# Optimization experiments

Measured on AMD Instinct MI355X. Metric: run time of the kernel, lower is better.

## Reference

```python
import jax
import jax.numpy as jnp
from jax import lax
import numpy as np

D_MODEL = 1024
BATCH = 8
SEQ = 4096
DEPTH = 1

GRID_W = 64
CTX_LEN = 256
EPS = 1e-6
MLA_HEADS = 8
MLA_NOPE = 64
MLA_ROPE = 32
MLA_V_HEAD = 64
MLA_Q_LORA = 384
MLA_KV_LORA = 256
MLA_WIDTH = MLA_HEADS * MLA_V_HEAD
MLA_SCALE = (MLA_NOPE + MLA_ROPE) ** -0.5
ROPE_AXIS_DIM = MLA_ROPE // 2
ROPE_THETA = 10000.0
Q_BLOCK = 128
GLA_HEADS = 4
GLA_HEAD_K = 128
GLA_HEAD_V = 128
GLA_KEY = GLA_HEADS * GLA_HEAD_K
GLA_VALUE = GLA_HEADS * GLA_HEAD_V
GLA_QSCALE = GLA_HEAD_K ** -0.5
GATE_RANK = 16
GATE_NORM = 16.0
GLA_CHUNK = 64
D_FF = 2816
CONV_W = 3
IN_SPLITS = (MLA_Q_LORA, MLA_KV_LORA, MLA_ROPE, GLA_KEY, GLA_KEY, GLA_VALUE, GLA_VALUE, 2 * GATE_RANK, 2 * D_MODEL)
IN_COLS = sum(IN_SPLITS)


def rms_norm(x, g):
    xf = x.astype(jnp.float32)
    y = xf * lax.rsqrt(jnp.mean(xf * xf, axis=-1, keepdims=True) + EPS)
    return (y * g.astype(jnp.float32)).astype(x.dtype)


def modulate(h, shift, scale):
    return h * (1 + scale) + shift


def split_columns(z):
    offsets = [int(o) for o in np.cumsum(IN_SPLITS)[:-1]]
    return jnp.split(z, offsets, axis=-1)


def heads(z, n_heads):
    return z.reshape(z.shape[:-1] + (n_heads, z.shape[-1] // n_heads))


def axial_angles(length):
    t = jnp.arange(length, dtype=jnp.int32)
    row = (t // GRID_W).astype(jnp.float32)
    col = (t % GRID_W).astype(jnp.float32)
    inv_freq = ROPE_THETA ** (-jnp.arange(0, ROPE_AXIS_DIM, 2, dtype=jnp.float32) / ROPE_AXIS_DIM)
    return row[:, None] * inv_freq, col[:, None] * inv_freq


def rotate_axis(x, ang):
    x1, x2 = jnp.split(x, 2, axis=-1)
    cos, sin = jnp.cos(ang), jnp.sin(ang)
    return jnp.concatenate([x1 * cos - x2 * sin, x2 * cos + x1 * sin], axis=-1)


def rope_2d(x, ang_row, ang_col):
    xf = x.astype(jnp.float32)
    xr, xc = xf[..., :ROPE_AXIS_DIM], xf[..., ROPE_AXIS_DIM:]
    return jnp.concatenate([rotate_axis(xr, ang_row), rotate_axis(xc, ang_col)], axis=-1).astype(x.dtype)


def mla_queries(q_c, q_norm_g, w_uq):
    q = heads(rms_norm(q_c, q_norm_g) @ w_uq, MLA_HEADS)
    return q[..., :MLA_NOPE], q[..., MLA_NOPE:]


def mla_keys_values(kv_c, kv_norm_g, w_ukv):
    kv = heads(rms_norm(kv_c, kv_norm_g) @ w_ukv, MLA_HEADS)
    return kv[..., :MLA_NOPE], kv[..., MLA_NOPE:]


def attention(q_nope, q_rope, k_nope, k_rope, v):
    b, lq = q_nope.shape[:2]
    nb = lq // Q_BLOCK

    def blocks(z):
        return jnp.moveaxis(z.reshape((b, nb, Q_BLOCK) + z.shape[2:]), 1, 0)

    def one_block(qs):
        qn, qr = qs
        s = jnp.einsum('bqhd,bkhd->bhqk', qn, k_nope) + jnp.einsum('bqhr,bkr->bhqk', qr, k_rope)
        p = jax.nn.softmax(s.astype(jnp.float32) * MLA_SCALE, axis=-1).astype(v.dtype)
        return jnp.einsum('bhqk,bkhd->bqhd', p, v)

    o = lax.map(one_block, (blocks(q_nope), blocks(q_rope)))
    return jnp.moveaxis(o, 0, 1).reshape(b, lq, MLA_WIDTH)


def to_chunks(z):
    b, l, h, d = z.shape
    return z.reshape(b, l // GLA_CHUNK, GLA_CHUNK, h, d).transpose(0, 3, 1, 2, 4)


def from_chunks(z):
    b, h, n, c, d = z.shape
    return z.transpose(0, 2, 3, 1, 4).reshape(b, n * c, h, d)


def chunk_state_terms(kc, vc, b_cum):
    b_last = b_cum[..., -1:, :]
    u = jnp.einsum('bhncd,bhncv->bhndv', kc * jnp.exp(b_last - b_cum), vc)
    decay = jnp.exp(b_last[..., 0, :])
    return decay, u


def scan_states(decay, u, s0):
    def step(s, inp):
        d, du = inp
        return d[..., None] * s + du, s

    s_final, s_in = lax.scan(step, s0, (jnp.moveaxis(decay, 2, 0), jnp.moveaxis(u, 2, 0)))
    return s_final, jnp.moveaxis(s_in, 0, 2)


def gla_direction(q, k, v, g, s0):
    qc, kc, vc = (to_chunks(z.astype(jnp.float32)) for z in (q, k, v))
    b_cum = jnp.cumsum(to_chunks(g), axis=3)
    decay, u = chunk_state_terms(kc, vc, b_cum)
    s_final, s_in = scan_states(decay, u, s0)
    qe = qc * jnp.exp(b_cum)
    mask = jnp.tril(jnp.ones((GLA_CHUNK, GLA_CHUNK), jnp.float32))
    a = jnp.einsum('bhncd,bhnsd->bhncs', qe, kc * jnp.exp(-b_cum)) * mask
    o = jnp.einsum('bhncs,bhnsv->bhncv', a, vc) + jnp.einsum('bhncd,bhndv->bhncv', qe, s_in)
    return from_chunks(o), s_final


def gla_final_state(k, v, g, s0):
    kc, vc = to_chunks(k.astype(jnp.float32)), to_chunks(v.astype(jnp.float32))
    decay, u = chunk_state_terms(kc, vc, jnp.cumsum(to_chunks(g), axis=3))
    s_final, _ = scan_states(decay, u, s0)
    return s_final


def flip(z):
    return jnp.flip(z, axis=1)


def gla_bidirectional(q, k, v, g_f, g_b, s_f, s_b):
    o_f, s_f_out = gla_direction(q, k, v, g_f, s_f)
    o_b, s_b_out = gla_direction(flip(q), flip(k), flip(v), flip(g_b), s_b)
    return o_f + flip(o_b), s_f_out, s_b_out


def gla_inputs(gq, gk, gv, glow, w_decay, b_decay):
    lf, lb = glow[..., :GATE_RANK], glow[..., GATE_RANK:]
    g_f = jax.nn.log_sigmoid((lf @ w_decay[0] + b_decay[0]).astype(jnp.float32)) / GATE_NORM
    g_b = jax.nn.log_sigmoid((lb @ w_decay[1] + b_decay[1]).astype(jnp.float32)) / GATE_NORM
    return (heads(gq, GLA_HEADS) * GLA_QSCALE, heads(gk, GLA_HEADS), heads(gv, GLA_HEADS),
            heads(g_f, GLA_HEADS), heads(g_b, GLA_HEADS))


def gla_branch(o, r, norm_g, w_br):
    y = rms_norm(o, norm_g).reshape(o.shape[0], o.shape[1], GLA_VALUE).astype(r.dtype) * jax.nn.silu(r)
    return y @ w_br


def merge_branches(br_mla, br_gla, gate_logits, w_out):
    g = jax.nn.sigmoid(gate_logits.astype(jnp.float32)).astype(br_mla.dtype)
    g_mla, g_gla = jnp.split(g, 2, axis=-1)
    return (g_mla * br_mla + g_gla * br_gla) @ w_out


def token_mixer(h, hc, w_in, q_norm_g, w_uq, kv_norm_g, w_ukv, w_decay, b_decay, gla_norm_g,
                w_br_mla, w_br_gla, w_out, ang_row, ang_col, update_ctx):
    q_c, kv_c, k_rope, gq, gk, gv, gr, glow, gate_logits = split_columns(h @ w_in)
    q_cc, kv_cc, k_rope_c, gq_c, gk_c, gv_c, gr_c, glow_c, gate_logits_c = split_columns(hc @ w_in)

    k_nope_c, v_c = mla_keys_values(kv_cc, kv_norm_g, w_ukv)
    k_nope, v = mla_keys_values(kv_c, kv_norm_g, w_ukv)
    q_nope, q_rope = mla_queries(q_c, q_norm_g, w_uq)
    q_rope = rope_2d(q_rope, ang_row[:, None, :], ang_col[:, None, :])
    k_rope = rope_2d(k_rope, ang_row, ang_col)
    o_mla = attention(q_nope, q_rope,
                      jnp.concatenate([k_nope, k_nope_c], axis=1),
                      jnp.concatenate([k_rope, k_rope_c], axis=1),
                      jnp.concatenate([v, v_c], axis=1))

    b = h.shape[0]
    s0 = jnp.zeros((b, GLA_HEADS, GLA_HEAD_K, GLA_HEAD_V), jnp.float32)
    qg_c, kg_c, vg_c, gf_c, gb_c = gla_inputs(gq_c, gk_c, gv_c, glow_c, w_decay, b_decay)
    qg, kg, vg, gf, gb = gla_inputs(gq, gk, gv, glow, w_decay, b_decay)
    if update_ctx:
        o_gla_c, s_f, s_b = gla_bidirectional(qg_c, kg_c, vg_c, gf_c, gb_c, s0, s0)
    else:
        s_f = gla_final_state(kg_c, vg_c, gf_c, s0)
        s_b = gla_final_state(flip(kg_c), flip(vg_c), flip(gb_c), s0)
    o_gla, _, _ = gla_bidirectional(qg, kg, vg, gf, gb, s_f, s_b)

    out_lat = merge_branches(o_mla @ w_br_mla, gla_branch(o_gla, gr, gla_norm_g, w_br_gla), gate_logits, w_out)
    out_ctx = None
    if update_ctx:
        q_nope_c, q_rope_c = mla_queries(q_cc, q_norm_g, w_uq)
        o_mla_c = attention(q_nope_c, q_rope_c, k_nope_c, k_rope_c, v_c)
        out_ctx = merge_branches(o_mla_c @ w_br_mla, gla_branch(o_gla_c, gr_c, gla_norm_g, w_br_gla),
                                 gate_logits_c, w_out)
    return out_lat, out_ctx


def depthwise_conv_grid(u, w, bias, rows, cols):
    b, l, ch = u.shape
    grid = u.reshape(b, rows, cols, ch)
    y = lax.conv_general_dilated(grid, w[:, :, None, :].astype(u.dtype), (1, 1), 'SAME',
                                 dimension_numbers=('NHWC', 'HWIO', 'NHWC'), feature_group_count=ch)
    return y.reshape(b, l, ch) + bias


def conv_ffn(h, w_up, conv_w, conv_b, w_down, rows, cols):
    val, gate = jnp.split(h @ w_up, 2, axis=-1)
    gate = depthwise_conv_grid(gate, conv_w, conv_b, rows, cols)
    return (jax.nn.gelu(gate, approximate=False) * val) @ w_down


def setup_inputs(seed: int = 0) -> dict:
    key = jax.random.key(seed)
    ks = jax.random.split(key, 24)
    f32 = jnp.float32

    def normal(k, shape, s=1.0):
        return s * jax.random.normal(k, shape, f32)

    def dense(k, shape, fan_in, gain=1.0):
        return normal(k, shape, gain * fan_in ** -0.5)

    def norm_gain(k, shape):
        return 1.0 + normal(k, shape, 0.05)

    return {
        "x": normal(ks[0], (BATCH, SEQ, D_MODEL)),
        "c": normal(ks[1], (BATCH, D_MODEL)),
        "ctx": normal(ks[2], (BATCH, CTX_LEN, D_MODEL)),
        "c_ctx": normal(ks[3], (D_MODEL,)),
        "w_ada": dense(ks[4], (DEPTH, D_MODEL, 6 * D_MODEL), D_MODEL, 0.5),
        "b_ada": normal(ks[5], (DEPTH, 6 * D_MODEL), 0.01),
        "norm1_g": norm_gain(ks[6], (DEPTH, D_MODEL)),
        "w_in": dense(ks[7], (DEPTH, D_MODEL, IN_COLS), D_MODEL),
        "q_norm_g": norm_gain(ks[8], (DEPTH, MLA_Q_LORA)),
        "w_uq": dense(ks[9], (DEPTH, MLA_Q_LORA, MLA_HEADS * (MLA_NOPE + MLA_ROPE)), MLA_Q_LORA),
        "kv_norm_g": norm_gain(ks[10], (DEPTH, MLA_KV_LORA)),
        "w_ukv": dense(ks[11], (DEPTH, MLA_KV_LORA, MLA_HEADS * (MLA_NOPE + MLA_V_HEAD)), MLA_KV_LORA),
        "gla_w_decay": dense(ks[12], (DEPTH, 2, GATE_RANK, GLA_KEY), GATE_RANK),
        "gla_b_decay": normal(ks[13], (DEPTH, 2, GLA_KEY), 0.1),
        "gla_norm_g": norm_gain(ks[14], (DEPTH, GLA_HEAD_V)),
        "w_br_mla": dense(ks[15], (DEPTH, MLA_WIDTH, D_MODEL), MLA_WIDTH),
        "w_br_gla": dense(ks[16], (DEPTH, GLA_VALUE, D_MODEL), GLA_VALUE),
        "w_out": dense(ks[17], (DEPTH, D_MODEL, D_MODEL), D_MODEL),
        "norm2_g": norm_gain(ks[18], (DEPTH, D_MODEL)),
        "w_up": dense(ks[19], (DEPTH, D_MODEL, 2 * D_FF), D_MODEL),
        "conv_w": dense(ks[20], (DEPTH, CONV_W, CONV_W, D_FF), CONV_W * CONV_W),
        "conv_b": normal(ks[21], (DEPTH, D_FF), 0.01),
        "w_down": dense(ks[22], (DEPTH, D_FF, D_MODEL), D_FF),
        "final_g": norm_gain(ks[23], (D_MODEL,)),
    }


def reference(x, c, ctx, c_ctx, w_ada, b_ada, norm1_g, w_in, q_norm_g, w_uq, kv_norm_g, w_ukv,
              gla_w_decay, gla_b_decay, gla_norm_g, w_br_mla, w_br_gla, w_out, norm2_g, w_up,
              conv_w, conv_b, w_down, final_g):
    length = x.shape[1]
    rows = length // GRID_W
# ... rest of the reference not shown
```

## Files before the change

### kernel.hip

```cpp
#include <hip/hip_runtime.h>
#include <hip/hip_cooperative_groups.h>
#include <cstdio>
#include <cstdint>
namespace cg = cooperative_groups;
namespace pg8 {
#define PG8_LAS __attribute__((address_space(3)))
typedef unsigned short bf16_t;
typedef short bf16x8 __attribute__((ext_vector_type(8)));
typedef float f32x4 __attribute__((ext_vector_type(4)));
typedef unsigned u32x4 __attribute__((ext_vector_type(4)));
constexpr int BM = 256, BK = 64, HALF = 128, HTB = HALF * BK * 2  , STAGE_BYTES = 8 * HTB, NXCD = 8, WGM = 8;

__host__ __device__ __forceinline__ int lds_byte(int r, int c) { const int st = (r >> 4) * 2 + (c >> 5), rr = r & 15, cc = c & 31, ob = rr * 64 + cc * 2; return st * 1024 + (ob ^ (((ob >> 9) & 1) << 5)); }
__host__ __device__ __forceinline__ void stage_rc(int b, int& R, int& C) { const int st = b / 1024, sb = b % 1024, swz = sb ^ (((sb >> 9) & 1) << 5); R = (st >> 1) * 16 + swz / 64; C = (st & 1) * 32 + (swz % 64) / 2; }
__host__ __device__ __forceinline__ int perm32(int rho) { const int n = rho >> 4, i = rho & 15; return 8 * (i >> 2) + 4 * n + (i & 3); }

struct Unit { int pm, pn; };
struct Gemm { const bf16_t* A; const bf16_t* Bt; int M, N, K, lda; };

struct StaticOrder {
    int nM, nN, nwg, G, c;
    __host__ __device__ void init(int M, int N, int G_, int c_) { nM = M / BM; nN = N / BM; nwg = nM * nN; G = G_; c = c_; }
    __host__ __device__ bool next(int i, Unit& u) const {
        const long L = (long)i * G + c; if (L >= nwg) return false;
// ... 541 lines not shown
            s[0] = d0[0] * s[0] + lo16(U.x); s[1] = d0[1] * s[1] + hi16(U.x); s[2] = d0[2] * s[2] + lo16(U.y); s[3] = d0[3] * s[3] + hi16(U.y);
            s[4] = d1[0] * s[4] + lo16(U.z); s[5] = d1[1] * s[5] + hi16(U.z); s[6] = d1[2] * s[6] + lo16(U.w); s[7] = d1[3] * s[7] + hi16(U.w); }
#pragma unroll 8
        for (int step = 0; step < 64; ++step) { const int n = dir ? 63 - step : step; bf16* p = S + ((size_t)combo * 64 + n) * 16384 + e;
            const v4u U = *(const v4u*)p; const float* dp = DEC + ((size_t)combo * 68 + 4 + n) * 128 + dk0; const f32x4 d0 = *(const f32x4*)dp, d1 = *(const f32x4*)(dp + 4);
            v4u o; o.x = pk2(s[0], s[1]); o.y = pk2(s[2], s[3]); o.z = pk2(s[4], s[5]); o.w = pk2(s[6], s[7]); if (!dry) *(v4u*)p = o;
            s[0] = d0[0] * s[0] + lo16(U.x); s[1] = d0[1] * s[1] + hi16(U.x); s[2] = d0[2] * s[2] + lo16(U.y); s[3] = d0[3] * s[3] + hi16(U.y);
            s[4] = d1[0] * s[4] + lo16(U.z); s[5] = d1[1] * s[5] + hi16(U.z); s[6] = d1[2] * s[6] + lo16(U.w); s[7] = d1[3] * s[7] + hi16(U.w); }
    }
}

DI void gla_c_unit(const Args& A, LAS unsigned char* lds, int u, int tid, int wave, int lane) {
    const bf16* Z = (const bf16*)(A.ws + WS_Z);
    const int b = u >> 8, h = (u >> 6) & 3, n = u & 63, m0 = b * SEQ + n * 64;
    gla_gates(lds, Z, m0, h, A.in[12], A.in[13], tid, wave, lane);
    LAS float* gbuf = (LAS float*)(lds + GL_GBUF);
    LAS bf16* qk = (LAS bf16*)(lds + GL_Y);
#pragma unroll
    for (int it = 0; it < 2; ++it) { const int s = tid & 63, dg = (tid >> 6) + 8 * it;
        const v4u qw = *(const v4u*)(Z + (size_t)(m0 + s) * ZW + ZGQ + h * 128 + dg * 8), kw = *(const v4u*)(Z + (size_t)(m0 + s) * ZW + ZGK + h * 128 + dg * 8);
        float r0[8], r1[8], r2[8], r3[8];
#pragma unroll
        for (int e = 0; e < 8; ++e) { const int d = dg * 8 + e; const unsigned qwd = qw[e >> 1], kwd = kw[e >> 1];
            const float qf = ((e & 1) ? hi16(qwd) : lo16(qwd)) * GLA_QSCALE, kf = (e & 1) ? hi16(kwd) : lo16(kwd);
            const float bf_ = gbuf[s * GP + d], bb_ = gbuf[(64 + s) * GP + d];
            r0[e] = qf * __expf(bf_); r1[e] = kf * __expf(-bf_); r2[e] = qf * __expf(bb_); r3[e] = kf * __expf(-bb_); }
        v4u o;
        o.x = pk2(r0[0], r0[1]); o.y = pk2(r0[2], r0[3]); o.z = pk2(r0[4], r0[5]); o.w = pk2(r0[6], r0[7]); *(LAS v4u*)(qk + (0 * 64 + s) * 136 + dg * 8) = o;
        o.x = pk2(r1[0], r1[1]); o.y = pk2(r1[2], r1[3]); o.z = pk2(r1[4], r1[5]); o.w = pk2(r1[6], r1[7]); *(LAS v4u*)(qk + (1 * 64 + s) * 136 + dg * 8) = o;
        o.x = pk2(r2[0], r2[1]); o.y = pk2(r2[2], r2[3]); o.z = pk2(r2[4], r2[5]); o.w = pk2(r2[6], r2[7]); *(LAS v4u*)(qk + (2 * 64 + s) * 136 + dg * 8) = o;
        o.x = pk2(r3[0], r3[1]); o.y = pk2(r3[2], r3[3]); o.z = pk2(r3[4], r3[5]); o.w = pk2(r3[6], r3[7]); *(LAS v4u*)(qk + (3 * 64 + s) * 136 + dg * 8) = o; }
    __syncthreads();
    LAS bf16* vT = (LAS bf16*)lds;
    LAS bf16* Am = (LAS bf16*)(lds + 18432);
    LAS float* part = (LAS float*)(lds + 27648);
#pragma unroll
    for (int it = 0; it < 2; ++it) { const int s = tid & 63, dg = (tid >> 6) + 8 * it;
        const v4u vw = *(const v4u*)(Z + (size_t)(m0 + s) * ZW + ZGV + h * 128 + dg * 8);
#pragma unroll
        for (int e = 0; e < 8; ++e) { const unsigned vwd = vw[e >> 1]; vT[(dg * 8 + e) * 72 + s] = (bf16)((e & 1) ? (vwd >> 16) : (vwd & 0xffffu)); } }
    const int fr = lane & 15, fq = lane >> 4;
#pragma unroll
    for (int bi = 0; bi < 2; ++bi) { const int blk = wave * 2 + bi, ib = blk >> 2, sb = blk & 3;
        f32x4 af_ = {0.f, 0.f, 0.f, 0.f}, ab_ = {0.f, 0.f, 0.f, 0.f};
#pragma unroll
        for (int ks = 0; ks < 4; ++ks) {
            const bf16x8 q0 = *(const LAS bf16x8*)(qk + (0 * 64 + ib * 16 + fr) * 136 + ks * 32 + fq * 8), k0 = *(const LAS bf16x8*)(qk + (1 * 64 + sb * 16 + fr) * 136 + ks * 32 + fq * 8);
            const bf16x8 q1 = *(const LAS bf16x8*)(qk + (2 * 64 + ib * 16 + fr) * 136 + ks * 32 + fq * 8), k1 = *(const LAS bf16x8*)(qk + (3 * 64 + sb * 16 + fr) * 136 + ks * 32 + fq * 8);
            af_ = MFMA16(q0, k0, af_); ab_ = MFMA16(q1, k1, ab_); }
#pragma unroll
        for (int j = 0; j < 4; ++j) { const int i = ib * 16 + 4 * fq + j, s = sb * 16 + fr; const float val = (s <= i ? af_[j] : 0.f) + (s >= i ? ab_[j] : 0.f); Am[i * 72 + s] = (bf16)f2bf(val); } }
    __syncthreads();
    const int ib = wave & 3, dvh = wave >> 2; const int combo0 = (b * 4 + h) * 2;
    const bf16* Sf = (const bf16*)A.out + ((size_t)(combo0 + 0) * 64 + n) * 16384; const bf16* Sb = (const bf16*)A.out + ((size_t)(combo0 + 1) * 64 + n) * 16384;
    bf16x8 bam[2], bqf[4], bqb[4];
#pragma unroll
    for (int ks = 0; ks < 2; ++ks) bam[ks] = *(const LAS bf16x8*)(Am + (ib * 16 + fr) * 72 + ks * 32 + fq * 8);
#pragma unroll
    for (int ks = 0; ks < 4; ++ks) { bqf[ks] = *(const LAS bf16x8*)(qk + (0 * 64 + ib * 16 + fr) * 136 + ks * 32 + fq * 8); bqb[ks] = *(const LAS bf16x8*)(qk + (2 * 64 + ib * 16 + fr) * 136 + ks * 32 + fq * 8); }
    f32x4 o[4]; float ss = 0.f;
#pragma unroll
    for (int dvi = 0; dvi < 4; ++dvi) { const int dvb = dvh * 4 + dvi; f32x4 acc = {0.f, 0.f, 0.f, 0.f};
#pragma unroll
        for (int ks = 0; ks < 2; ++ks) { const bf16x8 a = *(const LAS bf16x8*)(vT + (dvb * 16 + fr) * 72 + ks * 32 + fq * 8); acc = MFMA16(a, bam[ks], acc); }
#pragma unroll
        for (int ks = 0; ks < 4; ++ks) { const bf16x8 a = *(const bf16x8*)(Sf + (size_t)(dvb * 16 + fr) * 128 + ks * 32 + fq * 8); acc = MFMA16(a, bqf[ks], acc); }
#pragma unroll
        for (int ks = 0; ks < 4; ++ks) { const bf16x8 a = *(const bf16x8*)(Sb + (size_t)(dvb * 16 + fr) * 128 + ks * 32 + fq * 8); acc = MFMA16(a, bqb[ks], acc); }
        o[dvi] = acc; ss += (acc[0] * acc[0] + acc[1] * acc[1]) + (acc[2] * acc[2] + acc[3] * acc[3]); }
    ss += __shfl_xor(ss, 16); ss += __shfl_xor(ss, 32);
    if (fq == 0) part[dvh * 64 + ib * 16 + fr] = ss;
    __syncthreads();
    const float rstd = __builtin_amdgcn_rsqf((part[ib * 16 + fr] + part[64 + ib * 16 + fr]) * (1.f / 128.f) + EPS);
    const int row = m0 + ib * 16 + fr; const float* ng = A.in[14]; bf16* Y = (bf16*)(A.ws + WS_Y);
#pragma unroll
    for (int dvi = 0; dvi < 4; ++dvi) { const int dv0 = (dvh * 4 + dvi) * 16 + 4 * fq; const f32x4 g = *(const f32x4*)(ng + dv0);
        const v2u rw = *(const v2u*)(Z + (size_t)row * ZW + ZGR + h * 128 + dv0);
        const float r0 = lo16(rw.x), r1 = hi16(rw.x), r2 = lo16(rw.y), r3 = hi16(rw.y);
        const float y0 = o[dvi][0] * rstd * g[0] * (r0 * sigmoidf_(r0)), y1 = o[dvi][1] * rstd * g[1] * (r1 * sigmoidf_(r1)), y2 = o[dvi][2] * rstd * g[2] * (r2 * sigmoidf_(r2)), y3 = o[dvi][3] * rstd * g[3] * (r3 * sigmoidf_(r3));
        v2u w; w.x = pk2(y0, y1); w.y = pk2(y2, y3); *(v2u*)(Y + (size_t)row * 512 + h * 128 + dv0) = w; }
    __syncthreads();
}

constexpr int AT_STAGE = 22528, AT_VOFF = 13312, AT_NT = LK / 64;
constexpr float AT_THR = 8.f;
DI void attn_qk(f32x4 (&st)[4][2], const LAS unsigned char* Kt, const bf16x8 (&qf)[2][3], float nm0, float nm1, int fr, int fq) {
#pragma unroll
    for (int kb = 0; kb < 4; ++kb) { st[kb][0] = (f32x4){nm0, nm0, nm0, nm0}; st[kb][1] = (f32x4){nm1, nm1, nm1, nm1};
#pragma unroll
        for (int ks = 0; ks < 3; ++ks) { const bf16x8 kf = *(const LAS bf16x8*)(Kt + (kb * 16 + fr) * 208 + ks * 64 + fq * 16);
            st[kb][0] = MFMA16(kf, qf[0][ks], st[kb][0]); st[kb][1] = MFMA16(kf, qf[1][ks], st[kb][1]); } }
}
DI void attn_unit(const Args& A, LAS unsigned char* lds, int u, int tid, int wave, int lane, bool dry) {
    const int bh = u >> 4, qb = u & 15, b = bh >> 3, h = bh & 7, fr = lane & 15, fq = lane >> 4;
    bf16* Qn = (bf16*)(A.ws + WS_QN); const bf16* Qr = (const bf16*)(A.ws + WS_QR);
    const bf16* Kn = (const bf16*)(A.ws + WS_KN) + (size_t)bh * LK * 64; const bf16* Kr = (const bf16*)(A.ws + WS_KR) + (size_t)b * LK * 32; const bf16* VT = (const bf16*)(A.ws + WS_VT) + (size_t)bh * 64 * LK;
    bf16x8 qf[2][3];
#pragma unroll
    for (int qq = 0; qq < 2; ++qq) { const size_t row = (size_t)b * SEQ + qb * 256 + wave * 32 + qq * 16 + fr;
        qf[qq][0] = *(const bf16x8*)(Qn + row * 512 + h * 64 + fq * 8); qf[qq][1] = *(const bf16x8*)(Qn + row * 512 + h * 64 + 32 + fq * 8); qf[qq][2] = *(const bf16x8*)(Qr + row * 256 + h * 32 + fq * 8); }
    f32x4 oacc[4][2];
#pragma unroll
    for (int i = 0; i < 4; ++i)
#pragma unroll
        for (int qq = 0; qq < 2; ++qq) oacc[i][qq] = (f32x4){0.f, 0.f, 0.f, 0.f};
    float mrun[2] = {0.f, 0.f}, lrun[2] = {0.f, 0.f};
    const int kkey = tid >> 3, kch = tid & 7, rkey = (tid >> 2) & 63, rch = tid & 3;
    v4u kreg, rreg = {0u, 0u, 0u, 0u}, vreg;
#define ATT_GLOAD(t) do { const int key0_ = (t) * 64; kreg = *(const v4u*)(Kn + (size_t)(key0_ + kkey) * 64 + kch * 8); if (tid < 256) rreg = *(const v4u*)(Kr + (size_t)(key0_ + rkey) * 32 + rch * 8); \
        vreg = *(const v4u*)(VT + (size_t)kkey * LK + key0_ + kch * 8); } while (0)
#define ATT_LSTORE(st_) do { LAS unsigned char* base_ = lds + (st_) * AT_STAGE; *(LAS v4u*)(base_ + kkey * 208 + kch * 16) = kreg; if (tid < 256) *(LAS v4u*)(base_ + rkey * 208 + 128 + rch * 16) = rreg; \
        *(LAS v4u*)(base_ + AT_VOFF + kkey * 144 + kch * 16) = vreg; } while (0)
#define ATT_STEP(T, CUR, NXT) do { \
        const int t_ = (T); const int sc_ = t_ % 3, sn_ = (t_ + 1) % 3, sl_ = (t_ + 2) % 3; \
        if (t_ + 2 < AT_NT) ATT_GLOAD(t_ + 2); \
        if (t_ + 1 < AT_NT) attn_qk(NXT, lds + sn_ * AT_STAGE, qf, -mrun[0], -mrun[1], fr, fq); \
        float mx_[2]; \
        _Pragma("unroll") for (int qq = 0; qq < 2; ++qq) { \
            float m_ = fmaxf(fmaxf(CUR[0][qq][0], CUR[0][qq][1]), fmaxf(CUR[0][qq][2], CUR[0][qq][3])); \
            _Pragma("unroll") for (int kb = 1; kb < 4; ++kb) m_ = fmaxf(m_, fmaxf(fmaxf(CUR[kb][qq][0], CUR[kb][qq][1]), fmaxf(CUR[kb][qq][2], CUR[kb][qq][3]))); \
            m_ = fmaxf(m_, __shfl_xor(m_, 16)); m_ = fmaxf(m_, __shfl_xor(m_, 32)); mx_[qq] = m_; } \
        if (__any((t_ == 0) || (mx_[0] > AT_THR) || (mx_[1] > AT_THR))) { \
            _Pragma("unroll") for (int qq = 0; qq < 2; ++qq) { const float dl_ = (t_ == 0) ? mx_[qq] : fmaxf(mx_[qq], 0.f), sf_ = __builtin_amdgcn_exp2f(-dl_); \
                mrun[qq] += dl_; lrun[qq] *= sf_; \
                _Pragma("unroll") for (int kb = 0; kb < 4; ++kb) { CUR[kb][qq] = CUR[kb][qq] - dl_; NXT[kb][qq] = NXT[kb][qq] - dl_; oacc[kb][qq] = oacc[kb][qq] * sf_; } } } \
        bf16x8 pf_[2][2]; \
        _Pragma("unroll") for (int qq = 0; qq < 2; ++qq) { float ps_ = 0.f; \
            _Pragma("unroll") for (int kb = 0; kb < 4; ++kb) _Pragma("unroll") for (int j = 0; j < 4; ++j) { const float p_ = __builtin_amdgcn_exp2f(CUR[kb][qq][j]); CUR[kb][qq][j] = p_; ps_ += p_; } \
            lrun[qq] += ps_; \
            _Pragma("unroll") for (int k2 = 0; k2 < 2; ++k2) pf_[k2][qq] = __builtin_bit_cast(bf16x8, pack8(CUR[2 * k2][qq], CUR[2 * k2 + 1][qq])); } \
        const LAS unsigned char* Vt_ = lds + sc_ * AT_STAGE + AT_VOFF; \
        _Pragma("unroll") for (int dvb = 0; dvb < 4; ++dvb) _Pragma("unroll") for (int k2 = 0; k2 < 2; ++k2) { const LAS unsigned char* vp_ = Vt_ + (dvb * 16 + fr) * 144 + (k2 * 32 + 4 * fq) * 2; \
            const v2u lo_ = *(const LAS v2u*)vp_, hi_ = *(const LAS v2u*)(vp_ + 32); v4u vv_; vv_.x = lo_.x; vv_.y = lo_.y; vv_.z = hi_.x; vv_.w = hi_.y; const bf16x8 vf_ = __builtin_bit_cast(bf16x8, vv_); \
            oacc[dvb][0] = MFMA16(vf_, pf_[k2][0], oacc[dvb][0]); oacc[dvb][1] = MFMA16(vf_, pf_[k2][1], oacc[dvb][1]); } \
        if (t_ + 2 < AT_NT) ATT_LSTORE(sl_); \
        __syncthreads(); } while (0)
    ATT_GLOAD(0); ATT_LSTORE(0); ATT_GLOAD(1); ATT_LSTORE(1); __syncthreads();
    f32x4 sta[4][2], stb[4][2];
    attn_qk(sta, lds, qf, 0.f, 0.f, fr, fq);
#pragma unroll
    for (int kb = 0; kb < 4; ++kb) { stb[kb][0] = (f32x4){0.f, 0.f, 0.f, 0.f}; stb[kb][1] = (f32x4){0.f, 0.f, 0.f, 0.f}; }
    for (int t = 0; t < AT_NT; t += 2) { ATT_STEP(t, sta, stb); ATT_STEP(t + 1, stb, sta); }
    if (!dry)
#pragma unroll
    for (int qq = 0; qq < 2; ++qq) { float l = lrun[qq]; l += __shfl_xor(l, 16); l += __shfl_xor(l, 32); const float inv = 1.f / l;
        const size_t row = (size_t)b * SEQ + qb * 256 + wave * 32 + qq * 16 + fr;
#pragma unroll
        for (int dvb = 0; dvb < 4; ++dvb) { const f32x4 o = oacc[dvb][qq] * inv; v2u w; w.x = pk2(o[0], o[1]); w.y = pk2(o[2], o[3]); *(v2u*)(Qn + row * 512 + h * 64 + dvb * 16 + 4 * fq) = w; } }
#undef ATT_STEP
#undef ATT_GLOAD
#undef ATT_LSTORE
}

DI float gelu1(float v) {
    const float av = fabsf(v), t = __builtin_amdgcn_rcpf(av * 0.2316418882f + 1.0f);
    float q = t * 0.5307027145f + (-0.7265760135f); q = q * t + 0.7107068705f; q = q * t + (-0.142248368f); q = q * t + 0.127414796f; q = q * t;
    const float e = __builtin_amdgcn_exp2f((v * v) * (-0.72134752044f)); const float m = v * (q * e);
    return v < 0.f ? m : v - m;
}
DI f32x2 up2(unsigned w) { return (f32x2){lo16(w), hi16(w)}; }
DI f32x2 gelu_pk(f32x2 v) {
    const f32x2 av = __builtin_elementwise_abs(v), d = av * 0.2316418882f + 1.0f;
    f32x2 t; t.x = __builtin_amdgcn_rcpf(d.x); t.y = __builtin_amdgcn_rcpf(d.y);
    f32x2 q = t * 0.5307027145f + (-0.7265760135f); q = q * t + 0.7107068705f; q = q * t + (-0.142248368f); q = q * t + 0.127414796f; q = q * t;
    const f32x2 s = (v * v) * (-0.72134752044f);
    f32x2 e; e.x = __builtin_amdgcn_exp2f(s.x); e.y = __builtin_amdgcn_exp2f(s.y);
    const f32x2 m = v * (q * e), r = v - m;
    f32x2 o; o.x = v.x < 0.f ? m.x : r.x; o.y = v.y < 0.f ? m.y : r.y; return o;
}
DI void conv_phase(const Args& A, int tid, bool dry) {
    bf16* VG = (bf16*)(A.ws + WS_Z); const bf16* cw = (const bf16*)(A.ws + WS_CONVW); const float* cb = A.in[21];
    const int gt = blockIdx.x * 512 + tid, GT = gridDim.x * 512;
    const v4u zero4 = {0u, 0u, 0u, 0u};
    for (int item = gt; item < NBATCH * 64 * 2 * 352; item += GT) {
        const int cgp = item % 352, rest = item / 352, half = rest & 1, r = (rest >> 1) & 63, b = rest >> 7, c0 = half * 32;
        f32x2 w[9][4];
#pragma unroll
        for (int tap = 0; tap < 9; ++tap) { const v4u ww = *(const v4u*)(cw + tap * FF + cgp * 8); w[tap][0] = up2(ww.x); w[tap][1] = up2(ww.y); w[tap][2] = up2(ww.z); w[tap][3] = up2(ww.w); }
        f32x2 bias[4]; { const f32x4 b0 = *(const f32x4*)(cb + cgp * 8), b1 = *(const f32x4*)(cb + cgp * 8 + 4); bias[0] = (f32x2){b0[0], b0[1]}; bias[1] = (f32x2){b0[2], b0[3]}; bias[2] = (f32x2){b1[0], b1[1]}; bias[3] = (f32x2){b1[2], b1[3]}; }
        const size_t m0 = (size_t)b * SEQ + r * 64;
        const bf16* gb = VG + FF + cgp * 8; bf16* vb = VG + cgp * 8;
        const bool ok0 = r > 0, ok2 = r < 63;
        v4u g[3][4];
#define CLOAD(dy, ok, c) (((ok) && (c) >= 0 && (c) < 64) ? *(const v4u*)(gb + (m0 + ((dy) - 1) * 64 + (c)) * FF2) : zero4)
        g[0][0] = zero4; g[1][0] = zero4; g[2][0] = zero4;
        g[0][1] = CLOAD(0, ok0, c0 - 1); g[1][1] = CLOAD(1, true, c0 - 1); g[2][1] = CLOAD(2, ok2, c0 - 1);
        g[0][2] = CLOAD(0, ok0, c0); g[1][2] = CLOAD(1, true, c0); g[2][2] = CLOAD(2, ok2, c0);
        g[0][3] = CLOAD(0, ok0, c0 + 1); g[1][3] = CLOAD(1, true, c0 + 1); g[2][3] = CLOAD(2, ok2, c0 + 1);
        v4u vnext = *(const v4u*)(vb + (m0 + c0) * FF2);
#pragma unroll 2
        for (int c = c0; c < c0 + 32; ++c) {
#pragma unroll
            for (int dy = 0; dy < 3; ++dy) { g[dy][0] = g[dy][1]; g[dy][1] = g[dy][2]; g[dy][2] = g[dy][3]; }
            g[0][3] = CLOAD(0, ok0, c + 2); g[1][3] = CLOAD(1, true, c + 2); g[2][3] = CLOAD(2, ok2, c + 2);
            const v4u vv = vnext; if (c + 1 < c0 + 32) vnext = *(const v4u*)(vb + (m0 + c + 1) * FF2);
            f32x2 acc[4] = {bias[0], bias[1], bias[2], bias[3]};
#pragma unroll
            for (int dy = 0; dy < 3; ++dy)
#pragma unroll
                for (int dx = 0; dx < 3; ++dx) { const v4u gg = g[dy][dx];
                    acc[0] += up2(gg.x) * w[dy * 3 + dx][0]; acc[1] += up2(gg.y) * w[dy * 3 + dx][1]; acc[2] += up2(gg.z) * w[dy * 3 + dx][2]; acc[3] += up2(gg.w) * w[dy * 3 + dx][3]; }
            const f32x2 o0 = gelu_pk(acc[0]) * up2(vv.x), o1 = gelu_pk(acc[1]) * up2(vv.y), o2 = gelu_pk(acc[2]) * up2(vv.z), o3 = gelu_pk(acc[3]) * up2(vv.w);
            v4u o; o.x = pk2(o0.x, o0.y); o.y = pk2(o1.x, o1.y); o.z = pk2(o2.x, o2.y); o.w = pk2(o3.x, o3.y);
            if (!dry) *(v4u*)(vb + (m0 + c) * FF2) = o;
        }
#undef CLOAD
    }
}

#define RLX_AGENT __ATOMIC_RELAXED, __HIP_MEMORY_SCOPE_AGENT
#define XB_TMO      128
#define XB_XCNT(j)  (256  + 64 * (j))
#define XB_XSUB(j)  (1280 + 64 * (j))
#define XB_XGEN(j)  (2304 + 64 * (j))
#define XB_TOP      3328
#define XB_TOPGEN   3392
#define XCD_BAR_WORDS 3456
#define XB_SPIN_CAP (1u << 18)

__device__ __forceinline__ unsigned xb_ld(unsigned* p)              { return __hip_atomic_load(p, __ATOMIC_RELAXED, __HIP_MEMORY_SCOPE_AGENT); }
__device__ __forceinline__ unsigned xb_add(unsigned* p, unsigned v) { return __hip_atomic_fetch_add(p, v, __ATOMIC_RELAXED, __HIP_MEMORY_SCOPE_AGENT); }
__device__ __forceinline__ unsigned xb_xcc_id() { return (unsigned)__builtin_amdgcn_s_getreg((3 << 11) | 20) & 0xFu; }
#define XB_SPIN(cond, bar) do { unsigned _sp = 0; while (cond) { __builtin_amdgcn_s_sleep(1); \
    if ((++_sp & 255u) == 0u) { if (xb_ld(&(bar)[XB_TMO])) break; if (_sp > XB_SPIN_CAP) { atomicAdd(&(bar)[XB_TMO], 1u); break; } } } } while (0)

struct XcdBarrier {
    unsigned* bar; unsigned x;
    volatile LAS unsigned* st;
};

__device__ __forceinline__ XcdBarrier xcd_barrier_post(unsigned* bar, volatile LAS unsigned* st) {
    XcdBarrier b; b.bar = bar; b.x = xb_xcc_id(); b.st = st;
// ... 12 lines not shown
        if ((++sp & 255u) == 0u) { if (xb_ld(&bar[XB_TMO])) break; if (sp > XB_SPIN_CAP) { atomicAdd(&bar[XB_TMO], 1u); break; } }
    }
    nloc = mine > 0u ? mine : 1u; nx = cnt > 0u ? cnt : 1u;
}

__device__ __forceinline__ void xcd_barrier(const XcdBarrier& b) {
    asm volatile("s_waitcnt vmcnt(0)" ::: "memory");
    __syncthreads();
    if (threadIdx.x == 0) {
        unsigned* bar = b.bar;
        __builtin_amdgcn_s_waitcnt(0);
        unsigned nloc = b.st[0], nx = b.st[1];
        if (nloc == 0u) { xcd_barrier_complete(bar, b.x, nloc, nx); b.st[0] = nloc; b.st[1] = nx; }
        const unsigned old = xb_add(&bar[XB_XSUB(b.x)], 1u);
        const unsigned gen = old / nloc;
        if (old + 1u == (gen + 1u) * nloc) {
            __builtin_amdgcn_fence(__ATOMIC_RELEASE, "agent");
            asm volatile("s_waitcnt vmcnt(0)" ::: "memory");
            const unsigned og = xb_add(&bar[XB_TOP], 1u);
            const unsigned tg = og / nx;
            if (og + 1u == (tg + 1u) * nx) xb_add(&bar[XB_TOPGEN], 1u);
            else XB_SPIN(xb_ld(&bar[XB_TOPGEN]) == tg, bar);
            __builtin_amdgcn_fence(__ATOMIC_ACQUIRE, "agent");
            xb_add(&bar[XB_XGEN(b.x)], 1u);
            asm volatile("s_waitcnt vmcnt(0)" ::: "memory");
        } else {
            XB_SPIN(xb_ld(&bar[XB_XGEN(b.x)]) == gen, bar);
            __builtin_amdgcn_fence(__ATOMIC_ACQUIRE, "agent");
            asm volatile("s_waitcnt vmcnt(0)" ::: "memory");
        }
    }
    __syncthreads();
}

#ifndef MK_DUP
#define MK_DUP 0
#endif
constexpr int LDS_BYTES = 147456;
constexpr int NPHASE = 13;
__global__ void __launch_bounds__(512, 2) mk_fwd(Args args) {
    extern __shared__ __attribute__((aligned(16))) unsigned char lds_raw[];
    LAS unsigned char* lds = (LAS unsigned char*)lds_raw;
    cg::grid_group grid = cg::this_grid();
    const int tid = threadIdx.x, lane = tid & 63, wave = __builtin_amdgcn_readfirstlane(tid >> 6);
    const int lo = args.ph_lo, hi = args.ph_hi;
    unsigned char* ws = args.ws;
    const int gw = blockIdx.x * 8 + wave, NGW = gridDim.x * 8;
    float* mod = (float*)(ws + WS_MOD);
#define IN(k) (lo <= (k) && (k) < hi)
    volatile LAS unsigned* bst = (volatile LAS unsigned*)(lds + LDS_BYTES - 64);
    if (tid < 2) bst[tid] = 0u;
    __syncthreads();
    XcdBarrier xbar = xcd_barrier_post((unsigned*)(ws + WS_BAR), bst);
    if (args.dup == 0x7fffffff) grid.sync();
#define SEAM(k) do { if (IN(k) && IN((k) + 1)) xcd_barrier(xbar); } while (0)
#define REP(bit) for (int rep_ = ((MK_DUP >> (bit)) & 1) ? 0 : 1; rep_ < 2; ++rep_)
#define DRY (rep_ == 0 && args.dup != 0)
    if (IN(0)) REP(0) { for (int it = blockIdx.x; it < 96; it += gridDim.x) p0_mod(args, (LAS float*)lds, tid, wave, lane, it); }
    SEAM(0);
    if (IN(1)) REP(1) {
        bf16* H = (bf16*)(ws + WS_H);
        for (int row = gw; row < MA; row += 2 * NGW) { const int r1 = row + NGW; const bool two = r1 < MA;
            const int b0 = row < ML ? (row >> 12) : 8, b1 = two ? (r1 < ML ? (r1 >> 12) : 8) : b0;
            const float* x0 = row < ML ? args.in[0] + (size_t)row * 1024 : args.in[2] + (size_t)(row - ML) * 1024;
            const float* x1 = two ? (r1 < ML ? args.in[0] + (size_t)r1 * 1024 : args.in[2] + (size_t)(r1 - ML) * 1024) : nullptr;
            rownorm_mod2(x0, x1, args.in[6], mod + b0 * 6144, mod + b0 * 6144 + 1024, mod + b1 * 6144, mod + b1 * 6144 + 1024, H + (size_t)row * 1024, H + (size_t)r1 * 1024, lane); }
        p0_transposes(args, lds, tid, wave, lane);
    }
    SEAM(1);
    if (IN(2)) run_inproj(lds, args);
    SEAM(2);
    if (IN(3)) {
        if ((MK_DUP >> 3) & 1) { run_gemm(lds, args, -args.dup, (const bf16*)(ws + WS_Z) + ZQ, ZW, (const bf16*)(ws + WS_WUQ), ML, 768, 384);
            run_gemm(lds, args, -args.dup, (const bf16*)(ws + WS_Z) + ZKV, ZW, (const bf16*)(ws + WS_WUKV), MA, 1024, 256); ropek_phase(args, tid); }
        run_gemm(lds, args, 2, (const bf16*)(ws + WS_Z) + ZQ, ZW, (const bf16*)(ws + WS_WUQ), ML, 768, 384);
        run_gemm(lds, args, 3, (const bf16*)(ws + WS_Z) + ZKV, ZW, (const bf16*)(ws + WS_WUKV), MA, 1024, 256);
        ropek_phase(args, tid);
        bias2_phase(args, wave, lane);
        REP(4) for (int u = (int)gridDim.x - 1 - (int)blockIdx.x; u < 2176; u += gridDim.x) gla_a_unit(args, lds, u, tid, wave, lane);
    }
    SEAM(3);
    if (IN(4)) {
        REP(5) gla_scan(args, tid, DRY);
        REP(6) for (int u = blockIdx.x; u < 1024; u += gridDim.x) attn_unit(args, lds, u, tid, wave, lane, DRY);
    }
    SEAM(4);
    if (IN(5)) {
        REP(7) for (int u = blockIdx.x; u < 2048; u += gridDim.x) gla_c_unit(args, lds, u, tid, wave, lane);
        { if ((MK_DUP >> 8) & 1) run_gemm(lds, args, -args.dup, (const bf16*)(ws + WS_QN), 512, (const bf16*)(ws + WS_WBRM), ML, 1024, 512); run_gemm(lds, args, 4, (const bf16*)(ws + WS_QN), 512, (const bf16*)(ws + WS_WBRM), ML, 1024, 512); }
    }
    SEAM(5);
    if (IN(6)) { if ((MK_DUP >> 9) & 1) run_gemm(lds, args, -args.dup, (const bf16*)(ws + WS_Y), 512, (const bf16*)(ws + WS_WBRG), ML, 1024, 512); run_gemm(lds, args, 5, (const bf16*)(ws + WS_Y), 512, (const bf16*)(ws + WS_WBRG), ML, 1024, 512); }
    SEAM(6);
    if (IN(7)) { if ((MK_DUP >> 10) & 1) run_gemm(lds, args, -args.dup, (const bf16*)(ws + WS_T1), 1024, (const bf16*)(ws + WS_WOUT), ML, 1024, 1024); run_gemm(lds, args, 6, (const bf16*)(ws + WS_T1), 1024, (const bf16*)(ws + WS_WOUT), ML, 1024, 1024); }
    SEAM(7);
    if (IN(9)) { if ((MK_DUP >> 12) & 1) run_gemm(lds, args, 1, (const bf16*)(ws + WS_H), 1024, (const bf16*)(ws + WS_WUP), ML, FF2, 1024); run_gemm(lds, args, 1, (const bf16*)(ws + WS_H), 1024, (const bf16*)(ws + WS_WUP), ML, FF2, 1024); }
    SEAM(9);
    if (IN(10)) REP(13) conv_phase(args, tid, DRY);
    SEAM(10);
    if (IN(11)) { if ((MK_DUP >> 14) & 1) run_gemm(lds, args, -args.dup, (const bf16*)(ws + WS_Z), FF2, (const bf16*)(ws + WS_WDOWN), ML, 1024, FF); run_gemm(lds, args, 7, (const bf16*)(ws + WS_Z), FF2, (const bf16*)(ws + WS_WDOWN), ML, 1024, FF); }
    if ((MK_DUP >> 16) & 1) { for (int i = 0; i < 10; ++i) xcd_barrier(xbar); }
    SEAM(11);
    if (IN(12)) {
        const float* fg = args.in[23];
        for (int row = gw; row < ML; row += 2 * NGW) { const int r1 = (row + NGW < ML) ? row + NGW : row;
            f32x4* xr0 = (f32x4*)(args.out + (size_t)row * 1024) + lane; f32x4* xr1 = (f32x4*)(args.out + (size_t)r1 * 1024) + lane; f32x4 v0[4], v1[4]; float s0 = 0.f, s1 = 0.f;
#pragma unroll
            for (int j = 0; j < 4; ++j) { v0[j] = xr0[64 * j]; v1[j] = xr1[64 * j]; }
#pragma unroll
            for (int j = 0; j < 4; ++j) { s0 += (v0[j].x * v0[j].x + v0[j].y * v0[j].y) + (v0[j].z * v0[j].z + v0[j].w * v0[j].w); s1 += (v1[j].x * v1[j].x + v1[j].y * v1[j].y) + (v1[j].z * v1[j].z + v1[j].w * v1[j].w); }
#pragma unroll
            for (int o = 1; o < 64; o <<= 1) { s0 += __shfl_xor(s0, o); s1 += __shfl_xor(s1, o); }
            const float q0 = __builtin_amdgcn_rsqf(s0 * (1.f / 1024.f) + EPS), q1 = __builtin_amdgcn_rsqf(s1 * (1.f / 1024.f) + EPS);
#pragma unroll
            for (int j = 0; j < 4; ++j) { const f32x4 gg = ((const f32x4*)fg)[lane + 64 * j]; xr0[64 * j] = v0[j] * q0 * gg; if (r1 != row) xr1[64 * j] = v1[j] * q1 * gg; } }
    }
#undef REP
#undef DRY
#undef IN
#undef SEAM
}

#ifndef MK_SPLIT
#define MK_SPLIT 0
#endif
extern "C" void kernel_launch(void* const* d_in, const int* in_sizes, int n_in, void* d_out, int out_size, void* d_ws, size_t ws_size, hipStream_t stream) {
    static int grid = 0;
    if (grid == 0) {
        if (n_in != 24 || out_size != ML * DM || ws_size < WS_END) { fprintf(stderr, "kernel_launch: unexpected shapes (n_in %d out %d ws %zu)\n", n_in, out_size, ws_size); grid = -1; return; }
        int dev = 0, cus = 0, per_cu = 0;
        hipGetDevice(&dev); hipDeviceGetAttribute(&cus, hipDeviceAttributeMultiprocessorCount, dev);
        if (hipFuncSetAttribute((const void*)mk_fwd, hipFuncAttributeMaxDynamicSharedMemorySize, LDS_BYTES) != hipSuccess) { fprintf(stderr, "kernel_launch: hipFuncSetAttribute failed\n"); grid = -1; return; }
        if (hipOccupancyMaxActiveBlocksPerMultiprocessor(&per_cu, (const void*)mk_fwd, 512, LDS_BYTES) != hipSuccess || per_cu < 1) { fprintf(stderr, "kernel_launch: occupancy query says %d\n", per_cu); per_cu = 1; }
        (void)hipGetLastError();
        grid = cus * 1;
        fprintf(stderr, "kernel_launch: grid %d (cus %d per_cu %d)\n", grid, cus, per_cu);
    }
    if (grid < 0) return;
    hipMemsetAsync((char*)d_ws, 0, WS_ZERO_BYTES, stream);
    Args a{};
    for (int i = 0; i < 24; ++i) a.in[i] = (const float*)d_in[i];
    a.out = (float*)d_out; a.ws = (unsigned char*)d_ws;
#if MK_SPLIT
    for (int ph = 0; ph < NPHASE; ++ph) { a.ph_lo = ph; a.ph_hi = ph + 1; void* kargs[] = {&a};
        hipError_t e = hipLaunchCooperativeKernel((const void*)mk_fwd, dim3(grid), dim3(512), kargs, LDS_BYTES, stream);
        if (e != hipSuccess) { fprintf(stderr, "cooperative launch failed (phase %d): %s\n", ph, hipGetErrorString(e)); break; } }
#else
    a.ph_lo = 0; a.ph_hi = NPHASE; a.dup = 1; void* kargs[] = {&a};
    hipError_t e = hipLaunchCooperativeKernel((const void*)mk_fwd, dim3(grid), dim3(512), kargs, LDS_BYTES, stream);
    if (e != hipSuccess) fprintf(stderr, "cooperative launch failed: %s (grid %d)\n", hipGetErrorString(e), grid);
#endif
}
```

Before: 2.310 ms.

## Switch MLA attention to 32x32x16 MFMA with interleaved QK/PV software pipeline

Rewrites the MLA attention inner loop to use 32x32x16 bf16 MFMA tiles, one 32-row query tile per wave, in place of pairs of 16x16 tiles. The next tile's QK^T MFMAs are interleaved with the current tile's exp and PV MFMAs in four groups, with K/V fragments double-buffered in registers and ordering pinned by sched_barriers. It also uses max3 and permlane32_swap for the row max, a padded V stride with split 8-byte LDS stores, and remaps blocks so consecutive attention units land on the same XCD. The goals are fewer MFMA issues, overlap of softmax with matrix work, and better L2 locality. The costs are heavier register pressure and fragile hand-scheduled inline asm, including fixed s_nop padding.

```diff
diff --git a/kernel.hip b/kernel.hip
--- a/kernel.hip
+++ b/kernel.hip
@@ -647,72 +647,91 @@
     __syncthreads();
 }
 
-constexpr int AT_STAGE = 22528, AT_VOFF = 13312, AT_NT = LK / 64;
+typedef float f32x16 __attribute__((ext_vector_type(16)));
+#define MFMA32(a, b, c) __builtin_amdgcn_mfma_f32_32x32x16_bf16((a), (b), (c), 0, 0, 0)
+constexpr int AT_VP = 136;
+constexpr int AT_VOFF = 13312, AT_STAGE = AT_VOFF + 64 * AT_VP, AT_NT = LK / 64;
 constexpr float AT_THR = 8.f;
-DI void attn_qk(f32x4 (&st)[4][2], const LAS unsigned char* Kt, const bf16x8 (&qf)[2][3], float nm0, float nm1, int fr, int fq) {
-#pragma unroll
-    for (int kb = 0; kb < 4; ++kb) { st[kb][0] = (f32x4){nm0, nm0, nm0, nm0}; st[kb][1] = (f32x4){nm1, nm1, nm1, nm1};
-#pragma unroll
-        for (int ks = 0; ks < 3; ++ks) { const bf16x8 kf = *(const LAS bf16x8*)(Kt + (kb * 16 + fr) * 208 + ks * 64 + fq * 16);
-            st[kb][0] = MFMA16(kf, qf[0][ks], st[kb][0]); st[kb][1] = MFMA16(kf, qf[1][ks], st[kb][1]); } }
+DI f32x16 splat16(float v) { return (f32x16){v, v, v, v, v, v, v, v, v, v, v, v, v, v, v, v}; }
+DI void attn_qk(f32x16 (&st)[2], const LAS unsigned char* Kt, const bf16x8 (&qf)[6], float nm, int l31, int hi) {
+#pragma unroll
+    for (int kb = 0; kb < 2; ++kb) { st[kb] = splat16(nm);
+#pragma unroll
+        for (int ks = 0; ks < 6; ++ks) { const bf16x8 kf = *(const LAS bf16x8*)(Kt + (kb * 32 + l31) * 208 + ks * 32 + hi * 16); st[kb] = MFMA32(kf, qf[ks], st[kb]); } }
 }
 DI void attn_unit(const Args& A, LAS unsigned char* lds, int u, int tid, int wave, int lane, bool dry) {
-    const int bh = u >> 4, qb = u & 15, b = bh >> 3, h = bh & 7, fr = lane & 15, fq = lane >> 4;
+    const int bh = u >> 4, qb = u & 15, b = bh >> 3, h = bh & 7, l31 = lane & 31, hi = lane >> 5;
     bf16* Qn = (bf16*)(A.ws + WS_QN); const bf16* Qr = (const bf16*)(A.ws + WS_QR);
     const bf16* Kn = (const bf16*)(A.ws + WS_KN) + (size_t)bh * LK * 64; const bf16* Kr = (const bf16*)(A.ws + WS_KR) + (size_t)b * LK * 32; const bf16* VT = (const bf16*)(A.ws + WS_VT) + (size_t)bh * 64 * LK;
-    bf16x8 qf[2][3];
-#pragma unroll
-    for (int qq = 0; qq < 2; ++qq) { const size_t row = (size_t)b * SEQ + qb * 256 + wave * 32 + qq * 16 + fr;
-        qf[qq][0] = *(const bf16x8*)(Qn + row * 512 + h * 64 + fq * 8); qf[qq][1] = *(const bf16x8*)(Qn + row * 512 + h * 64 + 32 + fq * 8); qf[qq][2] = *(const bf16x8*)(Qr + row * 256 + h * 32 + fq * 8); }
-    f32x4 oacc[4][2];
-#pragma unroll
-    for (int i = 0; i < 4; ++i)
-#pragma unroll
-        for (int qq = 0; qq < 2; ++qq) oacc[i][qq] = (f32x4){0.f, 0.f, 0.f, 0.f};
-    float mrun[2] = {0.f, 0.f}, lrun[2] = {0.f, 0.f};
+    const size_t row = (size_t)b * SEQ + qb * 256 + wave * 32 + l31;
+    bf16x8 qf[6];
+#pragma unroll
+    for (int ks = 0; ks < 4; ++ks) qf[ks] = *(const bf16x8*)(Qn + row * 512 + h * 64 + ks * 16 + hi * 8);
+#pragma unroll
+    for (int ks = 4; ks < 6; ++ks) qf[ks] = *(const bf16x8*)(Qr + row * 256 + h * 32 + (ks - 4) * 16 + hi * 8);
+    f32x16 oacc[2] = {splat16(0.f), splat16(0.f)};
+    float mrun = 0.f, lrun = 0.f;
     const int kkey = tid >> 3, kch = tid & 7, rkey = (tid >> 2) & 63, rch = tid & 3;
     v4u kreg, rreg = {0u, 0u, 0u, 0u}, vreg;
 #define ATT_GLOAD(t) do { const int key0_ = (t) * 64; kreg = *(const v4u*)(Kn + (size_t)(key0_ + kkey) * 64 + kch * 8); if (tid < 256) rreg = *(const v4u*)(Kr + (size_t)(key0_ + rkey) * 32 + rch * 8); \
         vreg = *(const v4u*)(VT + (size_t)kkey * LK + key0_ + kch * 8); } while (0)
 #define ATT_LSTORE(st_) do { LAS unsigned char* base_ = lds + (st_) * AT_STAGE; *(LAS v4u*)(base_ + kkey * 208 + kch * 16) = kreg; if (tid < 256) *(LAS v4u*)(base_ + rkey * 208 + 128 + rch * 16) = rreg; \
-        *(LAS v4u*)(base_ + AT_VOFF + kkey * 144 + kch * 16) = vreg; } while (0)
+        LAS unsigned char* vb_ = base_ + AT_VOFF + kkey * AT_VP + kch * 16; v2u v0_, v1_; v0_.x = vreg.x; v0_.y = vreg.y; v1_.x = vreg.z; v1_.y = vreg.w; *(LAS v2u*)vb_ = v0_; *(LAS v2u*)(vb_ + 8) = v1_; } while (0)
+#define AT_MAX3(a_, b_, c_) ({ float r_; asm("v_max3_f32 %0, %1, %2, %3" : "=v"(r_) : "v"(a_), "v"(b_), "v"(c_)); r_; })
+#define AT_KFRAG(i_) (*(const LAS bf16x8*)(Kt_ + (((i_) & 1) * 32 + l31) * 208 + ((i_) >> 1) * 32 + hi * 16))
+#define AT_VFRAG(dvb_, g_) ({ const LAS unsigned char* vp_ = Vt_ + ((dvb_) * 32 + l31) * AT_VP + (((g_) >> 1) * 32 + 16 * ((g_) & 1) + 4 * hi) * 2; \
+        const v2u lo_ = *(const LAS v2u*)vp_, hi_ = *(const LAS v2u*)(vp_ + 16); v4u vv_; vv_.x = lo_.x; vv_.y = lo_.y; vv_.z = hi_.x; vv_.w = hi_.y; __builtin_bit_cast(bf16x8, vv_); })
+#define AT_GROUP(g_, CUR, NXT, kc_, vc_, kn_, vn_) do { \
+        if ((g_) < 3) { kn_[0] = AT_KFRAG(3 * ((g_) + 1)); kn_[1] = AT_KFRAG(3 * ((g_) + 1) + 1); kn_[2] = AT_KFRAG(3 * ((g_) + 1) + 2); vn_[0] = AT_VFRAG(0, (g_) + 1); vn_[1] = AT_VFRAG(1, (g_) + 1); } \
+        NXT[(3 * (g_)) & 1] = MFMA32(kc_[0], qf[(3 * (g_)) >> 1], NXT[(3 * (g_)) & 1]); \
+        NXT[(3 * (g_) + 1) & 1] = MFMA32(kc_[1], qf[(3 * (g_) + 1) >> 1], NXT[(3 * (g_) + 1) & 1]); \
+        NXT[(3 * (g_) + 2) & 1] = MFMA32(kc_[2], qf[(3 * (g_) + 2) >> 1], NXT[(3 * (g_) + 2) & 1]); \
+        float e_[8]; \
+        _Pragma("unroll") for (int j = 0; j < 8; ++j) e_[j] = __builtin_amdgcn_exp2f(CUR[(g_) >> 1][8 * ((g_) & 1) + j]); \
+        v4u w_; w_.x = pk2(e_[0], e_[1]); w_.y = pk2(e_[2], e_[3]); w_.z = pk2(e_[4], e_[5]); w_.w = pk2(e_[6], e_[7]); const bf16x8 pf_ = __builtin_bit_cast(bf16x8, w_); \
+          \
+        asm volatile("s_nop 0\n\tv_add_f32 %0, %0, %1\n\tv_add_f32 %0, %0, %2\n\tv_add_f32 %0, %0, %3\n\tv_add_f32 %0, %0, %4\n\tv_add_f32 %0, %0, %5\n\tv_add_f32 %0, %0, %6\n\tv_add_f32 %0, %0, %7\n\tv_add_f32 %0, %0, %8" \
+                     : "+v"(ps_) : "v"(e_[0]), "v"(e_[1]), "v"(e_[2]), "v"(e_[3]), "v"(e_[4]), "v"(e_[5]), "v"(e_[6]), "v"(e_[7])); \
+        oacc[0] = MFMA32(vc_[0], pf_, oacc[0]); oacc[1] = MFMA32(vc_[1], pf_, oacc[1]); \
+        __builtin_amdgcn_sched_barrier(0); } while (0)
 #define ATT_STEP(T, CUR, NXT) do { \
         const int t_ = (T); const int sc_ = t_ % 3, sn_ = (t_ + 1) % 3, sl_ = (t_ + 2) % 3; \
         if (t_ + 2 < AT_NT) ATT_GLOAD(t_ + 2); \
-        if (t_ + 1 < AT_NT) attn_qk(NXT, lds + sn_ * AT_STAGE, qf, -mrun[0], -mrun[1], fr, fq); \
-        float mx_[2]; \
-        _Pragma("unroll") for (int qq = 0; qq < 2; ++qq) { \
-            float m_ = fmaxf(fmaxf(CUR[0][qq][0], CUR[0][qq][1]), fmaxf(CUR[0][qq][2], CUR[0][qq][3])); \
-            _Pragma("unroll") for (int kb = 1; kb < 4; ++kb) m_ = fmaxf(m_, fmaxf(fmaxf(CUR[kb][qq][0], CUR[kb][qq][1]), fmaxf(CUR[kb][qq][2], CUR[kb][qq][3]))); \
-            m_ = fmaxf(m_, __shfl_xor(m_, 16)); m_ = fmaxf(m_, __shfl_xor(m_, 32)); mx_[qq] = m_; } \
-        if (__any((t_ == 0) || (mx_[0] > AT_THR) || (mx_[1] > AT_THR))) { \
-            _Pragma("unroll") for (int qq = 0; qq < 2; ++qq) { const float dl_ = (t_ == 0) ? mx_[qq] : fmaxf(mx_[qq], 0.f), sf_ = __builtin_amdgcn_exp2f(-dl_); \
-                mrun[qq] += dl_; lrun[qq] *= sf_; \
-                _Pragma("unroll") for (int kb = 0; kb < 4; ++kb) { CUR[kb][qq] = CUR[kb][qq] - dl_; NXT[kb][qq] = NXT[kb][qq] - dl_; oacc[kb][qq] = oacc[kb][qq] * sf_; } } } \
-        bf16x8 pf_[2][2]; \
-        _Pragma("unroll") for (int qq = 0; qq < 2; ++qq) { float ps_ = 0.f; \
-            _Pragma("unroll") for (int kb = 0; kb < 4; ++kb) _Pragma("unroll") for (int j = 0; j < 4; ++j) { const float p_ = __builtin_amdgcn_exp2f(CUR[kb][qq][j]); CUR[kb][qq][j] = p_; ps_ += p_; } \
-            lrun[qq] += ps_; \
-            _Pragma("unroll") for (int k2 = 0; k2 < 2; ++k2) pf_[k2][qq] = __builtin_bit_cast(bf16x8, pack8(CUR[2 * k2][qq], CUR[2 * k2 + 1][qq])); } \
-        const LAS unsigned char* Vt_ = lds + sc_ * AT_STAGE + AT_VOFF; \
-        _Pragma("unroll") for (int dvb = 0; dvb < 4; ++dvb) _Pragma("unroll") for (int k2 = 0; k2 < 2; ++k2) { const LAS unsigned char* vp_ = Vt_ + (dvb * 16 + fr) * 144 + (k2 * 32 + 4 * fq) * 2; \
-            const v2u lo_ = *(const LAS v2u*)vp_, hi_ = *(const LAS v2u*)(vp_ + 32); v4u vv_; vv_.x = lo_.x; vv_.y = lo_.y; vv_.z = hi_.x; vv_.w = hi_.y; const bf16x8 vf_ = __builtin_bit_cast(bf16x8, vv_); \
-            oacc[dvb][0] = MFMA16(vf_, pf_[k2][0], oacc[dvb][0]); oacc[dvb][1] = MFMA16(vf_, pf_[k2][1], oacc[dvb][1]); } \
+        float mx_ = AT_MAX3(CUR[0][0], CUR[0][1], CUR[0][2]); \
+        _Pragma("unroll") for (int r = 3; r < 15; r += 2) mx_ = AT_MAX3(mx_, CUR[0][r], CUR[0][r + 1]); \
+        mx_ = AT_MAX3(mx_, CUR[0][15], CUR[1][0]); \
+        _Pragma("unroll") for (int r = 1; r < 15; r += 2) mx_ = AT_MAX3(mx_, CUR[1][r], CUR[1][r + 1]); \
+        mx_ = AT_MAX3(mx_, CUR[1][15], CUR[1][15]);     \
+        { const unsigned mu_ = __builtin_bit_cast(unsigned, mx_); const auto sw_ = __builtin_amdgcn_permlane32_swap(mu_, mu_, false, false); \
+          mx_ = fmaxf(__builtin_bit_cast(float, sw_[0]), __builtin_bit_cast(float, sw_[1])); } \
+        if (__any((t_ == 0) || (mx_ > AT_THR))) { \
+            const float dl_ = (t_ == 0) ? mx_ : fmaxf(mx_, 0.f), sf_ = (t_ == 0) ? 1.f : __builtin_amdgcn_exp2f(-dl_);     \
+            mrun += dl_; lrun *= sf_; CUR[0] = CUR[0] - dl_; CUR[1] = CUR[1] - dl_; oacc[0] = oacc[0] * sf_; oacc[1] = oacc[1] * sf_; } \
+        const LAS unsigned char* Kt_ = lds + sn_ * AT_STAGE; const LAS unsigned char* Vt_ = lds + sc_ * AT_STAGE + AT_VOFF; \
+        bf16x8 ka_[3], kb_[3], va_[2], vb_[2]; float ps_ = 0.f; \
+        NXT[0] = splat16(-mrun); NXT[1] = splat16(-mrun); \
+        ka_[0] = AT_KFRAG(0); ka_[1] = AT_KFRAG(1); ka_[2] = AT_KFRAG(2); va_[0] = AT_VFRAG(0, 0); va_[1] = AT_VFRAG(1, 0); \
+        __builtin_amdgcn_sched_barrier(0); \
+        AT_GROUP(0, CUR, NXT, ka_, va_, kb_, vb_); AT_GROUP(1, CUR, NXT, kb_, vb_, ka_, va_); AT_GROUP(2, CUR, NXT, ka_, va_, kb_, vb_); AT_GROUP(3, CUR, NXT, kb_, vb_, ka_, va_); \
+        lrun += ps_; \
         if (t_ + 2 < AT_NT) ATT_LSTORE(sl_); \
         __syncthreads(); } while (0)
     ATT_GLOAD(0); ATT_LSTORE(0); ATT_GLOAD(1); ATT_LSTORE(1); __syncthreads();
-    f32x4 sta[4][2], stb[4][2];
-    attn_qk(sta, lds, qf, 0.f, 0.f, fr, fq);
-#pragma unroll
-    for (int kb = 0; kb < 4; ++kb) { stb[kb][0] = (f32x4){0.f, 0.f, 0.f, 0.f}; stb[kb][1] = (f32x4){0.f, 0.f, 0.f, 0.f}; }
+    f32x16 sta[2], stb[2] = {splat16(0.f), splat16(0.f)};
+    attn_qk(sta, lds, qf, 0.f, l31, hi);
+    __builtin_amdgcn_sched_barrier(0); asm volatile("s_nop 15\n\ts_nop 15\n\ts_nop 15" ::: "memory"); __builtin_amdgcn_sched_barrier(0);
     for (int t = 0; t < AT_NT; t += 2) { ATT_STEP(t, sta, stb); ATT_STEP(t + 1, stb, sta); }
-    if (!dry)
-#pragma unroll
-    for (int qq = 0; qq < 2; ++qq) { float l = lrun[qq]; l += __shfl_xor(l, 16); l += __shfl_xor(l, 32); const float inv = 1.f / l;
-        const size_t row = (size_t)b * SEQ + qb * 256 + wave * 32 + qq * 16 + fr;
-#pragma unroll
-        for (int dvb = 0; dvb < 4; ++dvb) { const f32x4 o = oacc[dvb][qq] * inv; v2u w; w.x = pk2(o[0], o[1]); w.y = pk2(o[2], o[3]); *(v2u*)(Qn + row * 512 + h * 64 + dvb * 16 + 4 * fq) = w; } }
+    if (!dry) { const float inv = 1.f / (lrun + __shfl_xor(lrun, 32));
+#pragma unroll
+        for (int dvb = 0; dvb < 2; ++dvb)
+#pragma unroll
+            for (int rq = 0; rq < 4; ++rq) { v2u w; w.x = pk2(oacc[dvb][4 * rq] * inv, oacc[dvb][4 * rq + 1] * inv); w.y = pk2(oacc[dvb][4 * rq + 2] * inv, oacc[dvb][4 * rq + 3] * inv);
+                *(v2u*)(Qn + row * 512 + h * 64 + dvb * 32 + 8 * rq + 4 * hi) = w; } }
 #undef ATT_STEP
+#undef AT_GROUP
+#undef AT_KFRAG
+#undef AT_VFRAG
+#undef AT_MAX3
 #undef ATT_GLOAD
 #undef ATT_LSTORE
 }
@@ -891,7 +910,8 @@
     SEAM(3);
     if (IN(4)) {
         REP(5) gla_scan(args, tid, DRY);
-        REP(6) for (int u = blockIdx.x; u < 1024; u += gridDim.x) attn_unit(args, lds, u, tid, wave, lane, DRY);
+        const int G_ = (int)gridDim.x, vcu_ = (G_ % 8 == 0) ? ((int)blockIdx.x % 8) * (G_ / 8) + (int)blockIdx.x / 8 : (int)blockIdx.x;
+        REP(6) for (int u = vcu_; u < 1024; u += G_) attn_unit(args, lds, u, tid, wave, lane, DRY);
     }
     SEAM(4);
     if (IN(5)) {
```

After: 2.185 ms. 5.4% less time.
